# Kernel tuning notes

Measured on AMD Instinct MI355X. Metric: run time of the kernel, lower is better.

The kernel has to match this reference:

```python
"""Hybrid diffusion / flow-matching backbone layer over latent tokens with a context prefix.

Inputs:
  x      (BATCH, SEQ, D_MODEL)      noisy latent tokens (flattened GRID_W-wide latent grid)
  c      (BATCH, D_MODEL)           per-sample conditioning vector (timestep + pooled condition)
  ctx    (BATCH, CTX_LEN, D_MODEL)  context tokens (un-noised prefix, no grid, no position)
  c_ctx  (D_MODEL,)                 learned constant modulation vector for context tokens
  per-layer weights stacked on a leading DEPTH axis.
Output:
  latent stream (BATCH, SEQ, D_MODEL).

Per layer (pre-RMSNorm + adaLN shift/scale/gate on every sub-layer):
  1. macaron half-step SwiGLU FFN (residual weight 1/2)
  2. gated parallel token mixer on one normalised input: one combined input projection split into
     branch A (grouped-query attention, per-head RMS QK-norm, 2-D axial rotary on latent tokens;
     latent queries read latent + context keys in one softmax, context queries read context only)
     and branch B (real part of the 2-D DFT over (positions, group channels) for 4 channel groups,
     latent and context as separate sequences); each branch mapped to D_MODEL, merged with per-channel
     sigmoid gates from the input, then one output projection
  3. macaron half-step SwiGLU FFN (residual weight 1/2)
"""
import jax, jax.numpy as jnp
from jax import lax

D_MODEL = 1024
BATCH = 8
SEQ = 2048
DEPTH = 1

GRID_W = 64
CTX_LEN = 256
HEAD_DIM = 128
N_Q_HEADS = D_MODEL // HEAD_DIM
N_KV_HEADS = N_Q_HEADS // 4
GQA_GROUP = N_Q_HEADS // N_KV_HEADS
Q_WIDTH = N_Q_HEADS * HEAD_DIM
KV_WIDTH = N_KV_HEADS * HEAD_DIM
FOURIER_GROUP = 128
N_FOURIER_GROUPS = 4
FOURIER_WIDTH = N_FOURIER_GROUPS * FOURIER_GROUP
N_BRANCHES = 2
IN_WIDTH = Q_WIDTH + 2 * KV_WIDTH + FOURIER_WIDTH + N_BRANCHES * D_MODEL
D_FF = 2816
Q_BLOCK = 128
AXIS_ROPE_DIM = HEAD_DIM // 2
ROPE_THETA = 10000.0
EPS = 1e-6
N_MOD = 9
ATTN_SCALE = HEAD_DIM ** -0.5


def _rmsnorm(t, g):
    t32 = t.astype(jnp.float32)
    r = t32 * lax.rsqrt(jnp.mean(t32 * t32, axis=-1, keepdims=True) + EPS)
    return (r * g.astype(jnp.float32)).astype(t.dtype)


def _modulate(h, shift, scale):
    return h * (1.0 + scale) + shift


def _adaln(cond, w, b):
    return jax.nn.silu(cond) @ w + b


def _swiglu(h, w_in, w_out):
    gate, up = jnp.split(h @ w_in, 2, axis=-1)
    return (jax.nn.silu(gate) * up) @ w_out


def _axial_rope_tables(n_tokens, dtype):
    rows = n_tokens // GRID_W
    row_ids = jnp.repeat(jnp.arange(rows, dtype=jnp.float32), GRID_W)
    col_ids = jnp.tile(jnp.arange(GRID_W, dtype=jnp.float32), rows)
    inv_freq = ROPE_THETA ** (-jnp.arange(0, AXIS_ROPE_DIM, 2, dtype=jnp.float32) / AXIS_ROPE_DIM)
    ang = jnp.concatenate([row_ids[:, None] * inv_freq, col_ids[:, None] * inv_freq], axis=-1)
    return jnp.cos(ang).astype(dtype), jnp.sin(ang).astype(dtype)


def _apply_rope(t, cos, sin):
    t1, t2 = t[..., :AXIS_ROPE_DIM], t[..., AXIS_ROPE_DIM:]
    c, s = cos[None, :, None, :], sin[None, :, None, :]
    return jnp.concatenate([t1 * c - t2 * s, t2 * c + t1 * s], axis=-1)


def _heads_norm(t, n_heads, g):
    b, n = t.shape[:2]
    return _rmsnorm(t.reshape(b, n, n_heads, HEAD_DIM), g)


def _split_in(p):
    q, k, v, f, ga, gf = jnp.split(
        p,
        [Q_WIDTH, Q_WIDTH + KV_WIDTH, Q_WIDTH + 2 * KV_WIDTH,
         Q_WIDTH + 2 * KV_WIDTH + FOURIER_WIDTH,
         Q_WIDTH + 2 * KV_WIDTH + FOURIER_WIDTH + D_MODEL],
        axis=-1)
    return q, k, v, f, ga, gf


def _attend(q, k, v):
    s = jnp.einsum('bqkgd,bskd->bkgqs', q, k).astype(jnp.float32) * ATTN_SCALE
    p = jax.nn.softmax(s, axis=-1).astype(v.dtype)
    return jnp.einsum('bkgqs,bskd->bqkgd', p, v)


def _latent_attention(q, k, v, k_c, v_c):
    b, n = q.shape[:2]
    k_all = jnp.concatenate([k_c, k], axis=1)
    v_all = jnp.concatenate([v_c, v], axis=1)
    n_blk = n // Q_BLOCK
    qb = q.reshape(b, n_blk, Q_BLOCK, N_KV_HEADS, GQA_GROUP, HEAD_DIM)
    qb = jnp.moveaxis(qb, 1, 0)
    out = lax.map(lambda qblk: _attend(qblk, k_all, v_all), qb)
    return jnp.moveaxis(out, 0, 1).reshape(b, n, Q_WIDTH)


def _context_attention(q_c, k_c, v_c):
    b, n = q_c.shape[:2]
    qg = q_c.reshape(b, n, N_KV_HEADS, GQA_GROUP, HEAD_DIM)
    return _attend(qg, k_c, v_c).reshape(b, n, Q_WIDTH)


def _fourier_mix(f):
    b, n = f.shape[:2]
    fg = f.reshape(b, n, N_FOURIER_GROUPS, FOURIER_GROUP).astype(jnp.float32)
    y = jnp.fft.fft2(fg, axes=(1, 3), norm='ortho').real
    return y.reshape(b, n, FOURIER_WIDTH).astype(f.dtype)


def _merge(y_attn, y_four, ga, gf, w_ab, w_fb, w_o):
    merged = jax.nn.sigmoid(ga) * (y_attn @ w_ab) + jax.nn.sigmoid(gf) * (y_four @ w_fb)
    return merged @ w_o


def setup_inputs(seed: int = 0) -> dict:
    key = jax.random.key(seed)
    ks = jax.random.split(key, 20)
    L = DEPTH

    def w(k, shape, fan_in):
        return jax.random.normal(k, shape, jnp.float32) * fan_in ** -0.5

    def gain(k, shape):
        return 1.0 + 0.05 * jax.random.normal(k, shape, jnp.float32)

    return {
        'x': jax.random.normal(ks[0], (BATCH, SEQ, D_MODEL), jnp.float32),
        'c': jax.random.normal(ks[1], (BATCH, D_MODEL), jnp.float32),
        'ctx': jax.random.normal(ks[2], (BATCH, CTX_LEN, D_MODEL), jnp.float32),
        'c_ctx': jax.random.normal(ks[3], (D_MODEL,), jnp.float32),
        'w_ada': w(ks[4], (L, D_MODEL, N_MOD * D_MODEL), D_MODEL),
        'b_ada': 0.02 * jax.random.normal(ks[5], (L, N_MOD * D_MODEL), jnp.float32),
        'norm_ffn1': gain(ks[6], (L, D_MODEL)),
        'w_ffn1_in': w(ks[7], (L, D_MODEL, 2 * D_FF), D_MODEL),
        'w_ffn1_out': w(ks[8], (L, D_FF, D_MODEL), D_FF),
        'norm_mix': gain(ks[9], (L, D_MODEL)),
        'w_in': w(ks[10], (L, D_MODEL, IN_WIDTH), D_MODEL),
        'q_norm': gain(ks[11], (L, HEAD_DIM)),
        'k_norm': gain(ks[12], (L, HEAD_DIM)),
        'w_attn_branch': w(ks[13], (L, Q_WIDTH, D_MODEL), Q_WIDTH),
        'w_fourier_branch': w(ks[14], (L, FOURIER_WIDTH, D_MODEL), FOURIER_WIDTH),
        'w_out': w(ks[15], (L, D_MODEL, D_MODEL), D_MODEL),
        'norm_ffn2': gain(ks[16], (L, D_MODEL)),
        'w_ffn2_in': w(ks[17], (L, D_MODEL, 2 * D_FF), D_MODEL),
        'w_ffn2_out': w(ks[18], (L, D_FF, D_MODEL), D_FF),
    }


def reference(x, c, ctx, c_ctx, w_ada, b_ada, norm_ffn1, w_ffn1_in, w_ffn1_out, norm_mix,
              w_in, q_norm, k_norm, w_attn_branch, w_fourier_branch, w_out, norm_ffn2,
              w_ffn2_in, w_ffn2_out):
    n_lat = x.shape[1]
    cos, sin = _axial_rope_tables(n_lat, x.dtype)
    for i in range(DEPTH):
        last = i == DEPTH - 1
        mod = _adaln(c, w_ada[i], b_ada[i])[:, None, :]
        mod_c = _adaln(c_ctx, w_ada[i], b_ada[i])
        sh1, sc1, g1, sh2, sc2, g2, sh3, sc3, g3 = jnp.split(mod, N_MOD, axis=-1)
        csh1, csc1, cg1, csh2, csc2, cg2, csh3, csc3, cg3 = jnp.split(mod_c, N_MOD, axis=-1)

        x = x + 0.5 * g1 * _swiglu(_modulate(_rmsnorm(x, norm_ffn1[i]), sh1, sc1),
                                   w_ffn1_in[i], w_ffn1_out[i])
        ctx = ctx + 0.5 * cg1 * _swiglu(_modulate(_rmsnorm(ctx, norm_ffn1[i]), csh1, csc1),
                                        w_ffn1_in[i], w_ffn1_out[i])

        h = _modulate(_rmsnorm(x, norm_mix[i]), sh2, sc2)
        hc = _modulate(_rmsnorm(ctx, norm_mix[i]), csh2, csc2)
        q, k, v, f, ga, gf = _split_in(h @ w_in[i])
        q = _apply_rope(_heads_norm(q, N_Q_HEADS, q_norm[i]), cos, sin)
        k = _apply_rope(_heads_norm(k, N_KV_HEADS, k_norm[i]), cos, sin)
        v = v.reshape(v.shape[0], n_lat, N_KV_HEADS, HEAD_DIM)
        if last:
            k_c, v_c = jnp.split(hc @ w_in[i][:, Q_WIDTH:Q_WIDTH + 2 * KV_WIDTH], 2, axis=-1)
        else:
            q_c, k_c, v_c, f_c, ga_c, gf_c = _split_in(hc @ w_in[i])
        k_c = _heads_norm(k_c, N_KV_HEADS, k_norm[i])
        v_c = v_c.reshape(v_c.shape[0], v_c.shape[1], N_KV_HEADS, HEAD_DIM)

        y_attn = _latent_attention(q, k, v, k_c, v_c)
        mix = _merge(y_attn, _fourier_mix(f), ga, gf,
                     w_attn_branch[i], w_fourier_branch[i], w_out[i])
        if not last:
            q_c = _heads_norm(q_c, N_Q_HEADS, q_norm[i])
            mix_c = _merge(_context_attention(q_c, k_c, v_c), _fourier_mix(f_c), ga_c, gf_c,
                           w_attn_branch[i], w_fourier_branch[i], w_out[i])
            ctx = ctx + cg2 * mix_c
            ctx = ctx + 0.5 * cg3 * _swiglu(_modulate(_rmsnorm(ctx, norm_ffn2[i]), csh3, csc3),
                                            w_ffn2_in[i], w_ffn2_out[i])
        x = x + g2 * mix

        x = x + 0.5 * g3 * _swiglu(_modulate(_rmsnorm(x, norm_ffn2[i]), sh3, sc3),
                                   w_ffn2_in[i], w_ffn2_out[i])
    return x
```

## Files before the change

### kernel.hip

```cpp
#include <hip/hip_runtime.h>
#include <hip/hip_cooperative_groups.h>
#include <hip/hip_bf16.h>
#include <cstdio>
#include <cstdint>
namespace cg = cooperative_groups;

#ifndef MK_MULTI
#define MK_MULTI 0
#endif

#define LAS __attribute__((address_space(3)))
typedef unsigned short bf16_t;
typedef short bf16x8 __attribute__((ext_vector_type(8)));
typedef float f32x4 __attribute__((ext_vector_type(4)));
typedef float f32x16 __attribute__((ext_vector_type(16)));
typedef unsigned u32x4 __attribute__((ext_vector_type(4)));
typedef unsigned u32x2 __attribute__((ext_vector_type(2)));
typedef short s16x4 __attribute__((ext_vector_type(4)));

constexpr int DM = 1024, NB = 8, SEQ = 2048, CTXL = 256, NLAT = NB * SEQ, NCTX = NB * CTXL, NTOK = NLAT + NCTX;
constexpr int DFF = 2816, NMOD = 9 * DM, SKV = CTXL + SEQ;
constexpr float EPS = 1e-6f;

constexpr size_t MiB = 1u << 20;
constexpr size_t WS_MOD = 0, WS_ROPE = 384 * 1024, WS_BAR = 512 * 1024, WS_CNT = WS_BAR + 16384, BAR_BYTES = 16384 + 65536;
constexpr size_t WS_W1IN = 1 * MiB, WS_W1OUT = 12 * MiB, WS_WIN = 18 * MiB, WS_WF = 25 * MiB, WS_WAB = 27 * MiB, WS_WFB = 29 * MiB, WS_WO = 30 * MiB;
constexpr size_t WS_W2IN = 32 * MiB, WS_W2OUT = 43 * MiB, WS_DFT = 49 * MiB, WS_A = 65 * MiB, WS_CTX1 = 101 * MiB, WS_H = 109 * MiB;
constexpr size_t WS_Q = 109 * MiB, WS_K = 141 * MiB, WS_V = 150 * MiB, WS_GA = 159 * MiB, WS_GF = 191 * MiB, WS_FT = 223 * MiB, WS_YF = WS_A, WS_CTX1B = WS_FT, WS_X2 = WS_FT, WS_WFB2 = WS_W1IN, WS_ST3 = WS_CTX1, WS_SW3 = WS_CTX1 + 2 * MiB, WS_END = 255 * MiB;

constexpr int LDS_BYTES = 147456;
constexpr int LDS_MISC = 131072;

__device__ __forceinline__ unsigned cvt_pk_bf16(float lo, float hi) { unsigned r; asm volatile("v_cvt_pk_bf16_f32 %0, %1, %2" : "=v"(r) : "v"(lo), "v"(hi)); return r; }
__device__ __forceinline__ u32x4 pack8(f32x4 a, f32x4 b) { u32x4 w; w.x = cvt_pk_bf16(a[0], a[1]); w.y = cvt_pk_bf16(a[2], a[3]); w.z = cvt_pk_bf16(b[0], b[1]); w.w = cvt_pk_bf16(b[2], b[3]); return w; }
__device__ __forceinline__ void st16_wt(void* p, u32x4 v) {
    asm volatile("global_store_dwordx4 %0, %1, off sc1\n\ts_nop 1" :: "v"(p), "v"(v) : "memory");
}
__device__ __forceinline__ void unpack8(u32x4 w, f32x4& a, f32x4& b) {
    a[0] = __uint_as_float(w.x << 16); a[1] = __uint_as_float(w.x & 0xffff0000u); a[2] = __uint_as_float(w.y << 16); a[3] = __uint_as_float(w.y & 0xffff0000u);
    b[0] = __uint_as_float(w.z << 16); b[1] = __uint_as_float(w.z & 0xffff0000u); b[2] = __uint_as_float(w.w << 16); b[3] = __uint_as_float(w.w & 0xffff0000u); }
__device__ __forceinline__ float bf2f(bf16_t v) { return __uint_as_float((unsigned)v << 16); }
__device__ __forceinline__ bf16_t f2bf(float f) { unsigned u = __float_as_uint(f); return (bf16_t)((u + 0x7fffu + ((u >> 16) & 1u)) >> 16); }
__device__ __forceinline__ float sigmoidf_(float v) { return __builtin_amdgcn_rcpf(1.f + __builtin_amdgcn_exp2f(-1.4426950408889634f * v)); }
__device__ __forceinline__ float wave_sum(float v) {
#pragma unroll
    for (int o = 1; o < 64; o <<= 1) v += __shfl_xor(v, o);
    return v;
}

namespace pg8 {
constexpr int BM = 256, BK = 64, HALF = 128, HTB = HALF * BK * 2, STAGE_BYTES = 8 * HTB, NXCD = 8, WGM = 8;
__host__ __device__ __forceinline__ int lds_byte(int r, int c) { const int st = (r >> 4) * 2 + (c >> 5), rr = r & 15, cc = c & 31, ob = rr * 64 + cc * 2; return st * 1024 + (ob ^ (((ob >> 9) & 1) << 5)); }
__host__ __device__ __forceinline__ void stage_rc(int b, int& R, int& C) { const int st = b / 1024, sb = b % 1024, swz = sb ^ (((sb >> 9) & 1) << 5); R = (st >> 1) * 16 + swz / 64; C = (st & 1) * 32 + (swz % 64) / 2; }
__host__ __device__ __forceinline__ int perm32(int rho) { const int n = rho >> 4, i = rho & 15; return 8 * (i >> 2) + 4 * n + (i & 3); }

struct Unit { int pm, pn, sub; };
enum Kind { K_SWIGLU = 0, K_RES = 1, K_INPROJ = 2, K_FTSWAP = 3, K_CTXKV = 4, K_FOUR2 = 5, K_BRA = 6, K_BRB = 7, K_RESC0 = 8, K_RESC1 = 9 };

struct Sched {
    const bf16_t *A0, *A1, *A2, *B0, *B1, *B2; int nM0, nM1, nM2, nN0, nN1, nN2, k0, k1, k2; int n0, n1, n2; int G, c, K, direct; int kt0, kt1, kt2, ko1, ko2;
    static __device__ __forceinline__ int sel3(int sub, int v0, int v1, int v2) { const int m1 = -(int)(sub == 1), m2 = -(int)(sub == 2); return v0 ^ ((v0 ^ v1) & m1) ^ ((v0 ^ v2) & m2); }
    static __device__ __forceinline__ unsigned long long sel3p(int sub, const void* p0, const void* p1, const void* p2) {
        const unsigned long long v0 = (unsigned long long)p0, v1 = (unsigned long long)p1, v2 = (unsigned long long)p2, m1 = -(unsigned long long)(sub == 1), m2 = -(unsigned long long)(sub == 2);
        return v0 ^ ((v0 ^ v1) & m1) ^ ((v0 ^ v2) & m2); }
    __device__ __forceinline__ bool next(int i, Unit& u) const {
        if (direct == 1) { if (i > 0) return false; const int x = c & 7, s = c >> 3; u.sub = s >> 4; u.pm = s & 7; u.pn = 2 * x + ((s >> 3) & 1); return true; }
        if (direct == 2) {
            if (i > 1 || c >= n0) return false; u.sub = i;
            const int nwg = nM0 * nN0; int wgid; { const int q = nwg / NXCD, r = nwg % NXCD, xcd = c % NXCD, off = c / NXCD; wgid = (xcd < r ? xcd * (q + 1) : r * (q + 1) + (xcd - r) * q) + off; }
            const int nig = WGM * nN0, gid = wgid / nig, fm = gid * WGM, gsz = (nM0 - fm) < WGM ? (nM0 - fm) : WGM;
            u.pm = fm + ((wgid % nig) % gsz); u.pn = (wgid % nig) / gsz; return true; }
        const long L = (long)i * G + c;
        if (L >= n0 + n1 + n2) return false;
        const int sub = (L >= n0) + (L >= n0 + n1); u.sub = sub;
        const int l = (int)L - sel3(sub, 0, n0, n0 + n1), nM = sel3(sub, nM0, nM1, nM2), nN = sel3(sub, nN0, nN1, nN2);
        const int nwg = nM * nN; int wgid; { const int q = nwg / NXCD, r = nwg % NXCD, xcd = l % NXCD, off = l / NXCD; wgid = (xcd < r ? xcd * (q + 1) : r * (q + 1) + (xcd - r) * q) + off; }
        const int nig = WGM * nN, gid = wgid / nig, fm = gid * WGM, gsz = (nM - fm) < WGM ? (nM - fm) : WGM;
        u.pm = fm + ((wgid % nig) % gsz); u.pn = (wgid % nig) / gsz; return true;
    }
    __device__ __forceinline__ const char* aptr(const Unit& u) const { return (const char*)sel3p(u.sub, A0, A1, A2) + (size_t)u.pm * (size_t)(512 * K) + 2 * sel3(u.sub, 0, ko1, ko2); }
    __device__ __forceinline__ const char* bptr(const Unit& u) const { return (const char*)sel3p(u.sub, B0, B1, B2) + (size_t)u.pn * (size_t)(512 * K) + 2 * sel3(u.sub, 0, ko1, ko2); }
    __device__ __forceinline__ int ktiles(const Unit& u) const { return sel3(u.sub, kt0, kt1, kt2); }
    __device__ __forceinline__ int kind(const Unit& u) const { return sel3(u.sub, k0, k1, k2); }
};

struct Epi {
    unsigned char* ws; float* out; const float* x; const float* ctx; int res_mode; const float* kg; const float* ng; const LAS float* rs;
    template <bool PERM> __device__ __forceinline__ void run(f32x4 (&acc)[2][2][4][2], const Unit& u, int kind, int wr, int wc, int fr_in, int fq_in) const {
        int fr = fr_in, fq = fq_in; asm volatile("" : "+v"(fr), "+v"(fq));
        const int rowt = u.pm * 256 + wr * 64 + fr;
        const int cw = wc * 32 + 8 * fq;
        if (kind == K_SWIGLU) {
            bf16_t* H = (bf16_t*)(ws + WS_H);
            const bool fn = (res_mode == 3);
            f32x4 sg[2], su[2];
            if (fn) { const float* sw = (const float*)(ws + WS_SW3) + (u.pm >> 3) * (2 * DFF) + u.pn * 256 + cw;
#pragma unroll
                for (int n = 0; n < 2; ++n) { sg[n] = *(const f32x4*)(sw + 4 * n); su[n] = *(const f32x4*)(sw + 128 + 4 * n); } }
#pragma unroll
            for (int ai = 0; ai < 2; ++ai)
#pragma unroll
                for (int m = 0; m < 4; ++m) {
                    const int row = rowt + ai * 128 + m * 16; f32x4 h[2];
                    const float rstd = fn ? rs[row & 2047] : 1.f;
#pragma unroll
                    for (int n = 0; n < 2; ++n) { f32x4 g = acc[ai][0][m][n], up = acc[ai][1][m][n]; if (fn) { g = g * rstd + sg[n]; up = up * rstd + su[n]; }
#pragma unroll
                        for (int e = 0; e < 4; ++e) h[n][e] = g[e] * sigmoidf_(g[e]) * up[e]; }
                    *(u32x4*)(H + (size_t)row * DFF + u.pn * 128 + cw) = pack8(h[0], h[1]);
                }
        } else if (kind == K_RES || kind == K_RESC0 || kind == K_RESC1) {
            const float* mod = (const float*)(ws + WS_MOD);
            const bool isctx = kind != K_RES, nobase = kind == K_RESC1;
            const bool in_bf = (res_mode != 0), out_bf = (res_mode == 1) || (res_mode == 0 && !isctx);
            const float* basef = isctx ? ctx : x; float* dstf = isctx ? (float*)(ws + (nobase ? WS_CTX1B : WS_CTX1)) : out;
            const bf16_t* baseb = res_mode == 1 ? (const bf16_t*)out : (const bf16_t*)(ws + WS_X2); bf16_t* dstb = res_mode == 0 ? (bf16_t*)out : (bf16_t*)(ws + WS_X2);
            const int gate_off = res_mode == 0 ? 2 * DM : (res_mode == 1 ? 5 * DM : 8 * DM); const float coef = res_mode == 1 ? 1.f : 0.5f;
            const int mrow = isctx ? 8 : (u.pm >> 3);
            const float* gp = mod + mrow * NMOD + gate_off + u.pn * 256 + cw;
            f32x4 gv[2][2], gg[2][2];
#pragma unroll
            for (int bj = 0; bj < 2; ++bj)
#pragma unroll
                for (int n = 0; n < 2; ++n) { gv[bj][n] = *(const f32x4*)(gp + bj * 128 + 4 * n) * coef; gg[bj][n] = gv[bj][n];
                    if (res_mode == 1) gg[bj][n] = *(const f32x4*)(ng + u.pn * 256 + cw + bj * 128 + 4 * n) * (*(const f32x4*)(mod + mrow * NMOD + 7 * DM + u.pn * 256 + cw + bj * 128 + 4 * n) + 1.0f); }
#pragma unroll
            for (int ai = 0; ai < 2; ++ai) {
                f32x4 bv[4][2][2];
#pragma unroll
                for (int m = 0; m < 4; ++m) { const size_t off = (size_t)(rowt + ai * 128 + m * 16) * DM + u.pn * 256 + cw;
#pragma unroll
                    for (int bj = 0; bj < 2; ++bj) {
                        if (in_bf) unpack8(__builtin_nontemporal_load((const u32x4*)(baseb + off + bj * 128)), bv[m][bj][0], bv[m][bj][1]);
                        else if (nobase) { bv[m][bj][0] = (f32x4){0.f, 0.f, 0.f, 0.f}; bv[m][bj][1] = bv[m][bj][0]; }
                        else { bv[m][bj][0] = __builtin_nontemporal_load((const f32x4*)(basef + off + bj * 128)); bv[m][bj][1] = __builtin_nontemporal_load((const f32x4*)(basef + off + bj * 128 + 4)); } } }
#pragma unroll
                for (int m = 0; m < 4; ++m) { const size_t off = (size_t)(rowt + ai * 128 + m * 16) * DM + u.pn * 256 + cw; float ss = 0.f;
#pragma unroll
                    for (int bj = 0; bj < 2; ++bj) { const f32x4 v0 = bv[m][bj][0] + gv[bj][0] * acc[ai][bj][m][0], v1 = bv[m][bj][1] + gv[bj][1] * acc[ai][bj][m][1];
                        if (out_bf) *(u32x4*)(dstb + off + bj * 128) = pack8(v0, v1);
                        else { *(f32x4*)(dstf + off + bj * 128) = v0; *(f32x4*)(dstf + off + bj * 128 + 4) = v1; }
                        if (res_mode == 1) {
                            *(u32x4*)((bf16_t*)(ws + WS_A) + off + bj * 128) = pack8(v0 * gg[bj][0], v1 * gg[bj][1]);
                            ss += (v0[0] * v0[0] + v0[1] * v0[1]) + (v0[2] * v0[2] + v0[3] * v0[3]) + (v1[0] * v1[0] + v1[1] * v1[1]) + (v1[2] * v1[2] + v1[3] * v1[3]); } }
                    if (res_mode == 1) { ss += __shfl_xor(ss, 16); ss += __shfl_xor(ss, 32);
                        if (fq == 0) ((float*)(ws + WS_ST3))[(size_t)(rowt + ai * 128 + m * 16) * 16 + u.pn * 4 + wc] = ss; } }
            }
        } else if (kind == K_INPROJ || kind == K_CTXKV) {
            bf16_t* dstb; int ld, rowadd, colb; bool sig = false;
            if (kind == K_INPROJ) {
                const int pn = u.pn;
                if (pn < 4) { dstb = (bf16_t*)(ws + WS_Q); ld = DM; rowadd = 0; colb = pn * 256; }
                else if (pn < 6) { dstb = (bf16_t*)(ws + (pn == 4 ? WS_K : WS_V)); ld = 256; rowadd = 256 * ((u.pm >> 3) + 1); colb = 0; }
                else if (pn < 10) { dstb = (bf16_t*)(ws + WS_GA); ld = DM; rowadd = 0; colb = (pn - 6) * 256; sig = true; }
                else { dstb = (bf16_t*)(ws + WS_GF); ld = DM; rowadd = 0; colb = (pn - 10) * 256; sig = true; }
            } else { dstb = (bf16_t*)(ws + (u.pn == 0 ? WS_K : WS_V)); ld = 256; rowadd = u.pm * (SKV - CTXL); colb = 0; }
#pragma unroll
            for (int ai = 0; ai < 2; ++ai)
#pragma unroll
                for (int m = 0; m < 4; ++m) {
                    const int row = rowt + ai * 128 + m * 16 + rowadd;
#pragma unroll
                    for (int bj = 0; bj < 2; ++bj) { f32x4 a = acc[ai][bj][m][0], b = acc[ai][bj][m][1];
                        if (sig) {
#pragma unroll
                            for (int e = 0; e < 4; ++e) { a[e] = sigmoidf_(a[e]); b[e] = sigmoidf_(b[e]); } }
                        *(u32x4*)(dstb + (size_t)row * ld + colb + bj * 128 + cw) = pack8(a, b); }
                }
            const bool isk = (kind == K_INPROJ) ? (u.pn == 4) : (u.pn == 0);
            if (isk) {
                asm volatile("s_waitcnt vmcnt(0)" ::: "memory"); __builtin_amdgcn_s_barrier(); asm volatile("" ::: "memory");
                const float* rt = (const float*)(ws + WS_ROPE); const bool rope = (kind == K_INPROJ);
                const int lane = fq * 16 + fr, wid = wr * 4 + wc, l16 = lane & 15;
                const f32x4 g1 = *(const f32x4*)(kg + 4 * l16), g2 = *(const f32x4*)(kg + 64 + 4 * l16);
#pragma unroll 4
                for (int it = 0; it < 16; ++it) { const int item = it * 32 + wid * 4 + (lane >> 4), r = item >> 1, hd = item & 1;
                    bf16_t* hp = dstb + (size_t)(u.pm * 256 + r + rowadd) * 256 + hd * 128 + 4 * l16;
                    const u32x2 w1 = *(const u32x2*)hp, w2 = *(const u32x2*)(hp + 64);
                    f32x4 t1 = {__uint_as_float(w1.x << 16), __uint_as_float(w1.x & 0xffff0000u), __uint_as_float(w1.y << 16), __uint_as_float(w1.y & 0xffff0000u)};
                    f32x4 t2 = {__uint_as_float(w2.x << 16), __uint_as_float(w2.x & 0xffff0000u), __uint_as_float(w2.y << 16), __uint_as_float(w2.y & 0xffff0000u)};
                    float ss = (t1[0] * t1[0] + t1[1] * t1[1]) + (t1[2] * t1[2] + t1[3] * t1[3]) + (t2[0] * t2[0] + t2[1] * t2[1]) + (t2[2] * t2[2] + t2[3] * t2[3]);
                    ss += __shfl_xor(ss, 1); ss += __shfl_xor(ss, 2); ss += __shfl_xor(ss, 4); ss += __shfl_xor(ss, 8);
                    const float rstd = 1.0f / sqrtf(ss * (1.0f / 128.0f) + EPS);
                    t1 = t1 * rstd * g1; t2 = t2 * rstd * g2;
                    if (rope) { const int n = ((u.pm & 7) * 256 + r); const int pos = l16 < 8 ? (n >> 6) : (n & 63); const float* rp = rt + 2 * (pos * 32 + ((4 * l16) & 31));
                        const f32x4 c0 = *(const f32x4*)rp, c1 = *(const f32x4*)(rp + 4); f32x4 o1, o2;
                        o1[0] = t1[0] * c0[0] - t2[0] * c0[1]; o2[0] = t2[0] * c0[0] + t1[0] * c0[1]; o1[1] = t1[1] * c0[2] - t2[1] * c0[3]; o2[1] = t2[1] * c0[2] + t1[1] * c0[3];
                        o1[2] = t1[2] * c1[0] - t2[2] * c1[1]; o2[2] = t2[2] * c1[0] + t1[2] * c1[1]; o1[3] = t1[3] * c1[2] - t2[3] * c1[3]; o2[3] = t2[3] * c1[2] + t1[3] * c1[3];
                        t1 = o1; t2 = o2; }
                    u32x2 q1, q2; q1.x = cvt_pk_bf16(t1[0], t1[1]); q1.y = cvt_pk_bf16(t1[2], t1[3]); q2.x = cvt_pk_bf16(t2[0], t2[1]); q2.y = cvt_pk_bf16(t2[2], t2[3]);
                    *(u32x2*)hp = q1; *(u32x2*)(hp + 64) = q2; }
            }
        } else if (kind == K_FTSWAP) {
            bf16_t* FT = (bf16_t*)(ws + WS_FT);
#pragma unroll
            for (int ai = 0; ai < 2; ++ai)
#pragma unroll
                for (int m = 0; m < 4; ++m) {
                    const int j = rowt + ai * 128 + m * 16; const int cs = j >> 9, g = (j >> 7) & 3, mm = j & 127;
#pragma unroll
                    for (int bj = 0; bj < 2; ++bj) { const int t0 = u.pn * 256 + bj * 128 + cw; const int b = t0 >> 11, n = t0 & 2047;
                        *(u32x4*)(FT + ((size_t)((b * 4 + g) * 128 + mm)) * 4096 + cs * 2048 + n) = pack8(acc[ai][bj][m][0], acc[ai][bj][m][1]); }
                }
        } else if (kind == K_FOUR2) {
            bf16_t* YF = (bf16_t*)(ws + WS_YF);
            unsigned* flag = (unsigned*)(ws + WS_CNT) + (size_t)(u.pm * 16 + u.pn) * 64;
            const int lane = fq * 16 + fr, wid = wr * 4 + wc;
            if (u.sub == 0) {
#pragma unroll
                for (int ai = 0; ai < 2; ++ai)
#pragma unroll
                    for (int m = 0; m < 4; ++m) { const int k = rowt + ai * 128 + m * 16;
#pragma unroll
                        for (int bj = 0; bj < 2; ++bj) { const int c = u.pn * 256 + bj * 128 + cw; const int b = c >> 9, cc = c & 511;
                            st16_wt(YF + (size_t)(b * SEQ + k) * 1024 + 512 + cc, pack8(acc[ai][bj][m][0], acc[ai][bj][m][1])); } }
                asm volatile("s_waitcnt vmcnt(0)" ::: "memory");
                if (lane == 0) __hip_atomic_fetch_add(flag, 1u, __ATOMIC_RELAXED, __HIP_MEMORY_SCOPE_AGENT);
            } else {
                if (wid == 0) { unsigned sp = 0;
                    while ((unsigned)__builtin_amdgcn_readfirstlane(__hip_atomic_load(flag, __ATOMIC_RELAXED, __HIP_MEMORY_SCOPE_AGENT)) < 8u) { __builtin_amdgcn_s_sleep(2); if (++sp > (1u << 13)) break; }
                    __builtin_amdgcn_fence(__ATOMIC_ACQUIRE, "agent"); asm volatile("s_waitcnt vmcnt(0)" ::: "memory"); }
                asm volatile("" ::: "memory"); __builtin_amdgcn_s_barrier(); asm volatile("" ::: "memory");
#pragma unroll
                for (int ai = 0; ai < 2; ++ai) {
                    u32x4 pc[4][2];
#pragma unroll
                    for (int m = 0; m < 4; ++m) { const int k = rowt + ai * 128 + m * 16;
#pragma unroll
                        for (int bj = 0; bj < 2; ++bj) { const int c = u.pn * 256 + bj * 128 + cw; const int b = c >> 9, cc = c & 511;
                            pc[m][bj] = __builtin_nontemporal_load((const u32x4*)(YF + (size_t)(b * SEQ + k) * 1024 + 512 + cc)); } }
#pragma unroll
                    for (int m = 0; m < 4; ++m) { const int k = rowt + ai * 128 + m * 16;
#pragma unroll
                        for (int bj = 0; bj < 2; ++bj) { const int c = u.pn * 256 + bj * 128 + cw; const int b = c >> 9, cc = c & 511; f32x4 p0, p1; unpack8(pc[m][bj], p0, p1);
                            *(u32x4*)(YF + (size_t)(b * SEQ + k) * 1024 + cc) = pack8(p0 + acc[ai][bj][m][0], p1 + acc[ai][bj][m][1]); } }
                }
            }
        } else {
            bf16_t* GA = (bf16_t*)(ws + WS_GA); const bf16_t* GF = (const bf16_t*)(ws + WS_GF);
#pragma unroll
            for (int ai = 0; ai < 2; ++ai) {
                u32x4 ra[4][2], rf[4][2];
#pragma unroll
                for (int m = 0; m < 4; ++m) { const size_t off = (size_t)(rowt + ai * 128 + m * 16) * DM + u.pn * 256 + cw;
#pragma unroll
                    for (int bj = 0; bj < 2; ++bj) { if (kind == K_BRA) { rf[m][bj] = *(const u32x4*)(GF + off + bj * 128); ra[m][bj] = __builtin_nontemporal_load((const u32x4*)(GA + off + bj * 128)); } else { rf[m][bj] = __builtin_nontemporal_load((const u32x4*)(GF + off + bj * 128)); ra[m][bj] = rf[m][bj]; } } }
#pragma unroll
                for (int m = 0; m < 4; ++m) { const size_t off = (size_t)(rowt + ai * 128 + m * 16) * DM + u.pn * 256 + cw;
#pragma unroll
                    for (int bj = 0; bj < 2; ++bj) { f32x4 g0, g1; unpack8(rf[m][bj], g0, g1);
                        if (kind == K_BRA) { f32x4 a0, a1; unpack8(ra[m][bj], a0, a1);
#pragma unroll
                            for (int e = 0; e < 4; ++e) { acc[ai][bj][m][0][e] *= a0[e] * __builtin_amdgcn_rcpf(g0[e]); acc[ai][bj][m][1][e] *= a1[e] * __builtin_amdgcn_rcpf(g1[e]); } }
                        else *(u32x4*)(GA + off + bj * 128) = pack8(g0 * acc[ai][bj][m][0], g1 * acc[ai][bj][m][1]); } }
            }
        }
    }
};

template <bool ALIGN_EPI, bool SP2, bool PERM = true>
__device__ __forceinline__ void gemm_phase(LAS unsigned char* lds, const Sched& S, const Epi& E, const int tid) {
    const int wid = __builtin_amdgcn_readfirstlane(tid >> 6), lane = tid & 63, wr = wid >> 2, wc = wid & 3, fr = lane & 15, fq = lane >> 4;
    const int K = S.K;
    unsigned voffA[2], voffB[2];
#pragma unroll
    for (int i = 0; i < 2; ++i) { int R, C; stage_rc(tid * 16 + i * 8192, R, C); const int Rb = PERM ? ((R & ~31) + perm32(R & 31)) : R;
        voffA[i] = (unsigned)(R * K + C) * 2u; voffB[i] = (unsigned)(Rb * K + C) * 2u; }
    const size_t kstep = (size_t)(BK * 2);
    const size_t hstep = (size_t)HALF * K * 2;
    const unsigned ldsw = (unsigned)wid * 1024u;
    const int aoff = lds_byte(wr * 64 + fr, fq * 8), boff = lds_byte(wc * 32 + fr, fq * 8);
#define PG8_SA(b, h) (((b) * 2 + (h)) * HTB)
#define PG8_SB(b, h) ((4 + (b) * 2 + (h)) * HTB)
#define PG8_STAGE(bufoff, gbase, voff) do { _Pragma("unroll") for (int _i = 0; _i < 2; ++_i) \
        __builtin_amdgcn_global_load_lds((const unsigned*)((const char*)(gbase) + (voff)[_i]), (LAS unsigned*)(lds + (bufoff) + ldsw + _i * 8192), 16, 0, 0); } while (0)
#define PG8_LDA(dst, b, h) do { _Pragma("unroll") for (int m = 0; m < 4; ++m) _Pragma("unroll") for (int k = 0; k < 2; ++k) dst[m][k] = *(const LAS bf16x8*)(lds + PG8_SA(b, h) + aoff + m * 2048 + k * 1024); } while (0)
#define PG8_LDB(dst, b, h) do { _Pragma("unroll") for (int n = 0; n < 2; ++n) _Pragma("unroll") for (int k = 0; k < 2; ++k) dst[n][k] = *(const LAS bf16x8*)(lds + PG8_SB(b, h) + boff + n * 2048 + k * 1024); } while (0)
#define PG8_MMA(ai, bj, At, Bt) do { __builtin_amdgcn_s_setprio(1); _Pragma("unroll") for (int m = 0; m < 4; ++m) _Pragma("unroll") for (int n = 0; n < 2; ++n) _Pragma("unroll") for (int k = 0; k < 2; ++k) \
        acc[ai][bj][m][n] = __builtin_amdgcn_mfma_f32_16x16x32_bf16(Bt[n][k], At[m][k], acc[ai][bj][m][n], 0, 0, 0); __builtin_amdgcn_s_setprio(0); } while (0)
#define PG8_WAIT_V(n) asm volatile("s_waitcnt vmcnt(" #n ")" ::: "memory")
#define PG8_WAIT_L(n) asm volatile("s_waitcnt lgkmcnt(" #n ")" ::: "memory")
#define PG8_BAR __builtin_amdgcn_s_barrier()
#define PG8_SCHED __builtin_amdgcn_sched_barrier(0)
    Unit cur, nxt; int ui = 0;
    if (!S.next(0, cur)) return;
    f32x4 acc[2][2][4][2];
#pragma unroll
    for (int a = 0; a < 2; ++a)
#pragma unroll
        for (int b = 0; b < 2; ++b)
#pragma unroll
            for (int m = 0; m < 4; ++m)
#pragma unroll
                for (int n = 0; n < 2; ++n) acc[a][b][m][n] = (f32x4){0.f, 0.f, 0.f, 0.f};
    bf16x8 At[4][2], B0[2][2], B1[2][2];
    const char* cA = S.aptr(cur); const char* cB = S.bptr(cur);
    if constexpr (SP2) {
        PG8_STAGE(PG8_SB(0, 0), cB, voffB); PG8_STAGE(PG8_SB(0, 1), cB + hstep, voffB); PG8_STAGE(PG8_SA(0, 0), cA, voffA); PG8_STAGE(PG8_SA(0, 1), cA + hstep, voffA);
        if (wr == 1) PG8_BAR;
        PG8_WAIT_V(2); PG8_BAR;
        PG8_STAGE(PG8_SB(1, 0), cB + kstep, voffB); PG8_STAGE(PG8_SA(1, 0), cA + kstep, voffA); PG8_STAGE(PG8_SB(1, 1), cB + hstep + kstep, voffB);
        PG8_WAIT_V(6); PG8_BAR;
    } else {
        PG8_STAGE(PG8_SB(0, 0), cB, voffB); PG8_STAGE(PG8_SA(0, 0), cA, voffA); PG8_STAGE(PG8_SB(0, 1), cB + hstep, voffB); PG8_STAGE(PG8_SA(0, 1), cA + hstep, voffA);
        if (wr == 1) PG8_BAR;
        PG8_WAIT_V(4); PG8_BAR;
        PG8_STAGE(PG8_SB(1, 0), cB + kstep, voffB); PG8_STAGE(PG8_SA(1, 0), cA + kstep, voffA); PG8_STAGE(PG8_SB(1, 1), cB + hstep + kstep, voffB);
        PG8_WAIT_V(6); PG8_BAR;
    }
    for (;;) {
        const bool has_next = S.next(ui + 1, nxt); const int nt = S.ktiles(cur);
        const char* nA = has_next ? S.aptr(nxt) : cA; const char* nB = has_next ? S.bptr(nxt) : cB;
        for (int t = 0; t < nt; t += 2) {
            const bool last = (t == nt - 2);
            const char* a1 = cA + (size_t)(t + 1) * kstep;
            const char* a2 = last ? nA : cA + (size_t)(t + 2) * kstep; const char* b2 = last ? nB : cB + (size_t)(t + 2) * kstep;
            const char* a3 = a2 + kstep; const char* b3 = b2 + kstep;
            if constexpr (SP2) {
            PG8_LDB(B0, 0, 0); PG8_LDB(B1, 0, 1); PG8_SCHED; PG8_LDA(At, 0, 0); PG8_STAGE(PG8_SA(1, 1), a1 + hstep, voffA);
            PG8_WAIT_V(8); PG8_WAIT_L(0); PG8_BAR; PG8_MMA(0, 0, At, B0); PG8_MMA(0, 1, At, B1); PG8_BAR; PG8_SCHED;
// ... 377 lines not shown
        const float* mp = mod + mrow * NMOD;
#pragma unroll
        for (int j = 0; j < 4; ++j) { const int c = 4 * lane + 256 * j; const f32x4 g = *(const f32x4*)(gain + c), sh = *(const f32x4*)(mp + sh_off + c), sc = *(const f32x4*)(mp + sc_off + c);
            const f32x4 o = (v[j] * rstd) * g * (sc + 1.0f) + sh; u32x2 w; w.x = cvt_pk_bf16(o[0], o[1]); w.y = cvt_pk_bf16(o[2], o[3]);
            *(u32x2*)(A + (size_t)r * DM + c) = w; }
    }
}

__device__ __forceinline__ void fix_head(bf16_t* hp, const float* g, const float* ropetab, int n, bool rope, int lane) {
    float t1 = bf2f(hp[lane]), t2 = bf2f(hp[lane + 64]);
    const float rstd = 1.0f / sqrtf(wave_sum(t1 * t1 + t2 * t2) * (1.0f / 128.0f) + EPS);
    t1 = t1 * rstd * g[lane]; t2 = t2 * rstd * g[lane + 64];
    float o1 = t1, o2 = t2;
    if (rope) { const int pos = lane < 32 ? (n >> 6) : (n & 63); const float c = ropetab[2 * (pos * 32 + (lane & 31))], s = ropetab[2 * (pos * 32 + (lane & 31)) + 1]; o1 = t1 * c - t2 * s; o2 = t2 * c + t1 * s; }
    hp[lane] = f2bf(o1); hp[lane + 64] = f2bf(o2);
}
__device__ __forceinline__ void fixup_phase(unsigned char* ws, const float* q_norm, const float* k_norm, int gw, int NGW, int lane) {
    bf16_t* Q = (bf16_t*)(ws + WS_Q); bf16_t* Kb = (bf16_t*)(ws + WS_K); const float* rt = (const float*)(ws + WS_ROPE);
    for (int r = gw; r < NTOK; r += NGW) {
        if (r < NLAT) { const int b = r >> 11, n = r & 2047;
            for (int h = 0; h < 8; ++h) fix_head(Q + (size_t)r * DM + h * 128, q_norm, rt, n, true, lane);
            for (int h = 0; h < 2; ++h) fix_head(Kb + (size_t)(b * SKV + CTXL + n) * 256 + h * 128, k_norm, rt, n, true, lane);
        } else { const int rc = r - NLAT, b = rc >> 8, n = rc & 255;
            for (int h = 0; h < 2; ++h) fix_head(Kb + (size_t)(b * SKV + n) * 256 + h * 128, k_norm, rt, 0, false, lane); }
    }
}

constexpr int NSTEPS = 15;
__host__ __device__ constexpr bool sync_after(int st) { return !(st == 7 || st == 9); }

__global__ void __launch_bounds__(512, 2) mk_fwd(Params p) {
    extern __shared__ __attribute__((aligned(16))) unsigned char lds_raw[];
    LAS unsigned char* lds = (LAS unsigned char*)lds_raw;
    const int G = gridDim.x, c = blockIdx.x, NGW = G * 8;
    const int lo = p.st_lo, hi = p.st_hi;
    unsigned char* const ws = p.ws;
    const float* const mod = (const float*)(ws + WS_MOD);
    bf16_t* const Abuf = (bf16_t*)(ws + WS_A);
#define IN(k) (lo <= (k) && (k) < hi)
    volatile LAS unsigned* bst = (volatile LAS unsigned*)(lds + LDS_MISC + 12288);
    if (threadIdx.x < 2) bst[threadIdx.x] = 0u;
    __syncthreads();
    XcdBarrier gbar; gbar.bar = (unsigned*)(ws + WS_BAR); gbar.x = 0; gbar.st = bst;
    if (hi - lo > 1) gbar = xcd_barrier_post((unsigned*)(ws + WS_BAR), bst);
    if (hi < 0) cg::this_grid().sync();
#define SEAM(k) do { if (IN(k) && IN((k) + 1)) { if (sync_after(k)) xcd_barrier(gbar); else { __syncthreads(); } } } while (0)
#define TIDS() int tid = threadIdx.x; asm volatile("" : "+v"(tid)); const int lane = tid & 63, wave = __builtin_amdgcn_readfirstlane(tid >> 6), gw = c * 8 + wave; (void)lane; (void)gw
#define GEMM1P(PRM, KK, a, b, nm, nn, kd, rm) do { const pg8::Sched S{(a), nullptr, nullptr, (b), nullptr, nullptr, (nm), 1, 1, (nn), 1, 1, (kd), (kd), (kd), (nm) * (nn), 0, 0, G, c, (KK), 0, (KK) / 64, (KK) / 64, (KK) / 64, 0, 0}; \
        const pg8::Epi E{ws, p.out, p.x, p.ctx, (rm), p.k_norm, p.norm_ffn2, (const LAS float*)(lds + LDS_MISC)}; pg8::gemm_phase<true, true, PRM>(lds, S, E, tid); } while (0)
#define GEMM1(KK, a, b, nm, nn, kd, rm) GEMM1P(true, KK, a, b, nm, nn, kd, rm)
    if (IN(0)) { TIDS(); prep_phase(p, lds, tid, lane, wave, G); }
    SEAM(0);
    if (IN(1)) { TIDS(); norm_phase<false>(p.x, p.ctx, nullptr, NTOK, p.norm_ffn1, mod, 0 * DM, 1 * DM, Abuf, gw, NGW, lane); }
    SEAM(1);
    if (IN(2)) { TIDS(); GEMM1(1024, Abuf, (const bf16_t*)(ws + WS_W1IN), NTOK / 256, 22, pg8::K_SWIGLU, 0);
        constexpr int NBUSY = (NTOK / 256) * 22 - 6 * 256;
        int t2 = threadIdx.x; asm volatile("" : "+v"(t2)); const int w2 = __builtin_amdgcn_readfirstlane(t2 >> 6);
        if (G == 256 && c >= NBUSY) late_weights(p, lds, t2, t2 & 63, (c - NBUSY) * 8 + w2, (256 - NBUSY) * 8);
        else if (G != 256) late_weights(p, lds, t2, t2 & 63, c * 8 + w2, NGW); }
    SEAM(2);
    if (IN(3)) { TIDS();
        const bf16_t* Hc = (const bf16_t*)(ws + WS_H) + (size_t)NLAT * DFF;
        const pg8::Sched S{(const bf16_t*)(ws + WS_H), Hc, Hc, (const bf16_t*)(ws + WS_W1OUT), (const bf16_t*)(ws + WS_W1OUT), (const bf16_t*)(ws + WS_W1OUT),
                           64, 8, 8, 4, 4, 4, pg8::K_RES, pg8::K_RESC0, pg8::K_RESC1, 256, 32, 32, G, c, DFF, 0, 44, 22, 22, 0, DFF / 2};
        const pg8::Epi E{ws, p.out, p.x, p.ctx, 0, p.k_norm, p.norm_ffn2, (const LAS float*)(lds + LDS_MISC)}; pg8::gemm_phase<true, true>(lds, S, E, tid); }
    SEAM(3);
    if (IN(4)) { TIDS(); norm_phase<true>(p.out, (const float*)(ws + WS_CTX1), (const float*)(ws + WS_CTX1B), NTOK, p.norm_mix, mod, 3 * DM, 4 * DM, Abuf, gw, NGW, lane); }
    SEAM(4);
    if (IN(5)) { TIDS();
        const pg8::Sched S{Abuf, (const bf16_t*)(ws + WS_WF), Abuf + (size_t)NLAT * DM, (const bf16_t*)(ws + WS_WIN), Abuf, (const bf16_t*)(ws + WS_WIN) + (size_t)1024 * DM,
                           64, 4, 8, 14, 64, 2, pg8::K_INPROJ, pg8::K_FTSWAP, pg8::K_CTXKV, 64 * 14, 256, 16, G, c, 1024, 0, 16, 16, 16, 0, 0};
        const pg8::Epi E{ws, p.out, p.x, p.ctx, 0, p.k_norm, p.norm_ffn2, (const LAS float*)(lds + LDS_MISC)}; pg8::gemm_phase<true, true>(lds, S, E, tid);
        if (G == 256 && c >= 144) {
            int t2 = threadIdx.x; asm volatile("" : "+v"(t2)); const int lane = t2 & 63;
            const int w2 = (c - 144) * 8 + __builtin_amdgcn_readfirstlane(t2 >> 6), nw2 = 112 * 8;
            for (int r = w2; r < 32 * 88; r += nw2) { const int kb = r / 88, n0 = (r % 88) * 64; const int isup = n0 >= DFF, j = isup ? n0 - DFF : n0;
                transpose_item(p.w_ffn2_in, 1024, 2 * DFF, (bf16_t*)(ws + WS_W2IN), kb, n0, 256 * (j >> 7) + (j & 127) + 128 * isup, lane); }
            for (int r = w2; r < 88 * 16; r += nw2) { const int kb = r >> 4, n0 = (r & 15) * 64; transpose_item(p.w_ffn2_out, DFF, 1024, (bf16_t*)(ws + WS_W2OUT), kb, n0, n0, lane); }
            for (int r = w2; r < 2 * 16 * 16; r += nw2) { const int hf = r >> 8, q = r & 255, kb = q >> 4, n0 = (q & 15) * 64;
                transpose_item(p.w_fb, 512, 1024, (bf16_t*)(ws + WS_WFB2) + hf * 512, kb, n0, n0, lane, 1024); }
        } }
    if (IN(5) && IN(7)) xcd_barrier(gbar);
    if (IN(7)) { TIDS();
        const pg8::Sched S{(const bf16_t*)(ws + WS_DFT), (const bf16_t*)(ws + WS_DFT), nullptr, (const bf16_t*)(ws + WS_FT), (const bf16_t*)(ws + WS_FT), nullptr, 8, 8, 1, 16, 16, 1, pg8::K_FOUR2, pg8::K_FOUR2, pg8::K_FOUR2, 128, 128, 0, G, c, 4096, 1, 32, 32, 32, 2048, 0};
        const pg8::Epi E{ws, p.out, p.x, p.ctx, 0, p.k_norm, p.norm_ffn2, (const LAS float*)(lds + LDS_MISC)}; pg8::gemm_phase<true, true>(lds, S, E, tid); }
    SEAM(7);
    if (IN(8)) { TIDS();
        const int x = c & 7, s = c >> 3; const int j0 = 2 * s; int nj = 2; asm volatile("" : "+s"(nj));
#pragma unroll 1
        for (int i = 0; i < nj; ++i) { const int j = j0 + i, kvh = j >> 5, h = kvh * 4 + ((j >> 3) & 3), qb = j & 7;
            att::bf16* Qb = (att::bf16*)(ws + WS_Q) + (size_t)(x * SEQ + qb * 256) * DM + h * 128;
            const att::bf16* Kh = (const att::bf16*)(ws + WS_K) + (size_t)x * SKV * 256 + kvh * 128;
            const att::bf16* Vh = (const att::bf16*)(ws + WS_V) + (size_t)x * SKV * 256 + kvh * 128;
            const int tu = tid;
            att::attn_unit(Qb, Kh, Vh, Qb, SKV, (char*)lds_raw, tu, p.q_norm, (const float*)(ws + WS_ROPE), qb * 256); }
        {
            int t2 = threadIdx.x; asm volatile("" : "+v"(t2)); const int ln = t2 & 63, wv = __builtin_amdgcn_readfirstlane(t2 >> 6);
            const bf16_t* W2 = (const bf16_t*)(ws + WS_W2IN); float* sw3 = (float*)(ws + WS_SW3);
            for (int n = c * 8 + wv; n < 2 * DFF; n += NGW) {
                const u32x4 w0 = *(const u32x4*)(W2 + (size_t)n * DM + 8 * ln), w1 = *(const u32x4*)(W2 + (size_t)n * DM + 512 + 8 * ln);
                f32x4 a0, a1, a2, a3; unpack8(w0, a0, a1); unpack8(w1, a2, a3);
#pragma unroll
                for (int b = 0; b < 8; ++b) { const float* sh = mod + b * NMOD + 6 * DM + 8 * ln;
                    const f32x4 s0 = *(const f32x4*)sh, s1 = *(const f32x4*)(sh + 4), s2 = *(const f32x4*)(sh + 512), s3 = *(const f32x4*)(sh + 516);
                    const f32x4 pr = a0 * s0 + a1 * s1 + a2 * s2 + a3 * s3; const float d = wave_sum((pr[0] + pr[1]) + (pr[2] + pr[3]));
                    if (ln == 0) sw3[b * (2 * DFF) + n] = d; }
            }
        }
    }
    SEAM(8);
    if (IN(9)) { TIDS();
        const pg8::Sched S{(const bf16_t*)(ws + WS_Q), (const bf16_t*)(ws + WS_YF), nullptr, (const bf16_t*)(ws + WS_WAB), (const bf16_t*)(ws + WS_WFB2), nullptr,
                           64, 64, 1, 4, 4, 1, pg8::K_BRA, pg8::K_BRB, pg8::K_BRB, 256, 256, 0, G, c, 1024, 2, 16, 8, 16, 0, 0};
        const pg8::Epi E{ws, p.out, p.x, p.ctx, 0, p.k_norm, p.norm_ffn2, (const LAS float*)(lds + LDS_MISC)}; pg8::gemm_phase<true, true>(lds, S, E, tid); }
    SEAM(9);
    SEAM(10);
    if (IN(11)) { TIDS(); GEMM1(1024, (const bf16_t*)(ws + WS_GA), (const bf16_t*)(ws + WS_WO), 64, 4, pg8::K_RES, 1); }
    if (IN(11) && IN(13)) xcd_barrier(gbar);
    if (IN(13)) { TIDS();
        {
            LAS float* rs = (LAS float*)(lds + LDS_MISC); const float* st3 = (const float*)(ws + WS_ST3) + (size_t)(c & 7) * 2048 * 16;
            for (int r = tid; r < 2048; r += 512) { const f32x4* sp = (const f32x4*)(st3 + (size_t)r * 16); const f32x4 q = (sp[0] + sp[1]) + (sp[2] + sp[3]);
                rs[r] = 1.0f / sqrtf(((q[0] + q[1]) + (q[2] + q[3])) * (1.0f / DM) + EPS); }
            __syncthreads();
        }
        GEMM1(1024, Abuf, (const bf16_t*)(ws + WS_W2IN), 64, 22, pg8::K_SWIGLU, 3); }
    SEAM(13);
    if (IN(14)) { TIDS(); GEMM1(DFF, (const bf16_t*)(ws + WS_H), (const bf16_t*)(ws + WS_W2OUT), 64, 4, pg8::K_RES, 2); }
#undef IN
#undef SEAM
#undef TIDS
#undef GEMM1
#undef GEMM1P
}

extern "C" void kernel_launch(void* const* d_in, const int* in_sizes, int n_in, void* d_out, int out_size, void* d_ws, size_t ws_size, hipStream_t stream) {
    static int grid = 0;
    if (grid == 0) {
        if (n_in != 19 || out_size != NLAT * DM || ws_size < WS_END) { fprintf(stderr, "kernel_launch: unexpected shapes (n_in %d out %d ws %zu)\n", n_in, out_size, ws_size); grid = -1; return; }
        int dev = 0, cus = 0, per_cu = 0;
        hipGetDevice(&dev); hipDeviceGetAttribute(&cus, hipDeviceAttributeMultiprocessorCount, dev);
        if (hipFuncSetAttribute((const void*)mk_fwd, hipFuncAttributeMaxDynamicSharedMemorySize, LDS_BYTES) != hipSuccess) { fprintf(stderr, "kernel_launch: hipFuncSetAttribute failed\n"); grid = -1; return; }
        hipOccupancyMaxActiveBlocksPerMultiprocessor(&per_cu, (const void*)mk_fwd, 512, LDS_BYTES);
        (void)hipGetLastError();
        if (cus != 256 || per_cu < 1) fprintf(stderr, "kernel_launch: note: cus %d per_cu %d (built for 256 x 1)\n", cus, per_cu);
        grid = 256;
    }
    if (grid < 0) return;
    Params p{};
    const float** pp = (const float**)&p;
    for (int i = 0; i < 19; ++i) pp[i] = (const float*)d_in[i];
    p.out = (float*)d_out; p.ws = (unsigned char*)d_ws;
    if (hipMemsetAsync((char*)d_ws + WS_BAR, 0, BAR_BYTES, stream) != hipSuccess) { fprintf(stderr, "kernel_launch: memset failed\n"); return; }
#if MK_MULTI
    int lo = 0;
    for (int st = 0; st < NSTEPS; ++st) {
        if (sync_after(st) || st == NSTEPS - 1) { p.st_lo = lo; p.st_hi = st + 1; hipLaunchKernelGGL(mk_fwd, dim3(grid), dim3(512), LDS_BYTES, stream, p); lo = st + 1; }
    }
#else
    p.st_lo = 0; p.st_hi = NSTEPS;
    void* args[] = {&p};
    hipError_t e = hipLaunchCooperativeKernel((const void*)mk_fwd, dim3(grid), dim3(512), args, LDS_BYTES, stream);
    if (e != hipSuccess) fprintf(stderr, "cooperative launch failed: %s\n", hipGetErrorString(e));
#endif
}
```

Baseline: 1.211 ms.

## Exploit DFT symmetry to halve the Fourier position-axis GEMM

```diff
diff --git a/kernel.hip b/kernel.hip
--- a/kernel.hip
+++ b/kernel.hip
@@ -54,7 +54,7 @@
 __host__ __device__ __forceinline__ void stage_rc(int b, int& R, int& C) { const int st = b / 1024, sb = b % 1024, swz = sb ^ (((sb >> 9) & 1) << 5); R = (st >> 1) * 16 + swz / 64; C = (st & 1) * 32 + (swz % 64) / 2; }
 __host__ __device__ __forceinline__ int perm32(int rho) { const int n = rho >> 4, i = rho & 15; return 8 * (i >> 2) + 4 * n + (i & 3); }
 
-struct Unit { int pm, pn, sub; };
+struct Unit { int pm, pn, sub, q; };
 enum Kind { K_SWIGLU = 0, K_RES = 1, K_INPROJ = 2, K_FTSWAP = 3, K_CTXKV = 4, K_FOUR2 = 5, K_BRA = 6, K_BRB = 7, K_RESC0 = 8, K_RESC1 = 9 };
 
 struct Sched {
@@ -64,7 +64,8 @@
         const unsigned long long v0 = (unsigned long long)p0, v1 = (unsigned long long)p1, v2 = (unsigned long long)p2, m1 = -(unsigned long long)(sub == 1), m2 = -(unsigned long long)(sub == 2);
         return v0 ^ ((v0 ^ v1) & m1) ^ ((v0 ^ v2) & m2); }
     __device__ __forceinline__ bool next(int i, Unit& u) const {
-        if (direct == 1) { if (i > 0) return false; const int x = c & 7, s = c >> 3; u.sub = s >> 4; u.pm = s & 7; u.pn = 2 * x + ((s >> 3) & 1); return true; }
+        u.q = 0;
+        if (direct == 1) { if (i > 0) return false; const int x = c & 7, s = c >> 3, r = s & 7; u.sub = 0; u.q = s >> 3; u.pm = r & 3; u.pn = 2 * x + (r >> 2); return true; }
         if (direct == 2) {
             if (i > 1 || c >= n0) return false; u.sub = i;
             const int nwg = nM0 * nN0; int wgid; { const int q = nwg / NXCD, r = nwg % NXCD, xcd = c % NXCD, off = c / NXCD; wgid = (xcd < r ? xcd * (q + 1) : r * (q + 1) + (xcd - r) * q) + off; }
@@ -78,8 +79,8 @@
         const int nig = WGM * nN, gid = wgid / nig, fm = gid * WGM, gsz = (nM - fm) < WGM ? (nM - fm) : WGM;
         u.pm = fm + ((wgid % nig) % gsz); u.pn = (wgid % nig) / gsz; return true;
     }
-    __device__ __forceinline__ const char* aptr(const Unit& u) const { return (const char*)sel3p(u.sub, A0, A1, A2) + (size_t)u.pm * (size_t)(512 * K) + 2 * sel3(u.sub, 0, ko1, ko2); }
-    __device__ __forceinline__ const char* bptr(const Unit& u) const { return (const char*)sel3p(u.sub, B0, B1, B2) + (size_t)u.pn * (size_t)(512 * K) + 2 * sel3(u.sub, 0, ko1, ko2); }
+    __device__ __forceinline__ const char* aptr(const Unit& u) const { return (const char*)sel3p(u.sub, A0, A1, A2) + (size_t)u.pm * (size_t)(512 * K) + 2 * sel3(u.sub, 0, ko1, ko2) + (direct == 1 ? 2048 * u.q : 0); }
+    __device__ __forceinline__ const char* bptr(const Unit& u) const { return (const char*)sel3p(u.sub, B0, B1, B2) + (size_t)u.pn * (size_t)(512 * K) + 2 * sel3(u.sub, 0, ko1, ko2) + (direct == 1 ? 2048 * u.q : 0); }
     __device__ __forceinline__ int ktiles(const Unit& u) const { return sel3(u.sub, kt0, kt1, kt2); }
     __device__ __forceinline__ int kind(const Unit& u) const { return sel3(u.sub, k0, k1, k2); }
 };
@@ -204,38 +205,39 @@
                 }
         } else if (kind == K_FOUR2) {
             bf16_t* YF = (bf16_t*)(ws + WS_YF);
-            unsigned* flag = (unsigned*)(ws + WS_CNT) + (size_t)(u.pm * 16 + u.pn) * 64;
-            const int lane = fq * 16 + fr, wid = wr * 4 + wc;
-            if (u.sub == 0) {
-#pragma unroll
-                for (int ai = 0; ai < 2; ++ai)
+            unsigned* flag = (unsigned*)(ws + WS_CNT) + (size_t)((u.pm * 16 + u.pn) * 4) * 64;
+            const int lane = fq * 16 + fr, wid = wr * 4 + wc, role = u.q;
+#define F2_WAIT(w) do { if (wid == 0) { unsigned sp_ = 0; while ((unsigned)__builtin_amdgcn_readfirstlane(__hip_atomic_load((w), __ATOMIC_RELAXED, __HIP_MEMORY_SCOPE_AGENT)) < 8u) { __builtin_amdgcn_s_sleep(2); if (++sp_ > (1u << 13)) break; } } } while (0)
+            if (role == 1 || role == 3) {
+                F2_WAIT(flag + (role == 1 ? 0 : 64)); if (role == 3) F2_WAIT(flag + 128);
+                if (wid == 0) { __builtin_amdgcn_fence(__ATOMIC_ACQUIRE, "agent"); asm volatile("s_waitcnt vmcnt(0)" ::: "memory"); }
+                asm volatile("" ::: "memory"); __builtin_amdgcn_s_barrier(); asm volatile("" ::: "memory");
+            }
+#pragma unroll
+            for (int ai = 0; ai < 2; ++ai) {
+                u32x4 t01[4][2], t2[4][2];
+                if (role == 1 || role == 3) {
 #pragma unroll
                     for (int m = 0; m < 4; ++m) { const int k = rowt + ai * 128 + m * 16;
 #pragma unroll
                         for (int bj = 0; bj < 2; ++bj) { const int c = u.pn * 256 + bj * 128 + cw; const int b = c >> 9, cc = c & 511;
-                            st16_wt(YF + (size_t)(b * SEQ + k) * 1024 + 512 + cc, pack8(acc[ai][bj][m][0], acc[ai][bj][m][1])); } }
-                asm volatile("s_waitcnt vmcnt(0)" ::: "memory");
-                if (lane == 0) __hip_atomic_fetch_add(flag, 1u, __ATOMIC_RELAXED, __HIP_MEMORY_SCOPE_AGENT);
-            } else {
-                if (wid == 0) { unsigned sp = 0;
-                    while ((unsigned)__builtin_amdgcn_readfirstlane(__hip_atomic_load(flag, __ATOMIC_RELAXED, __HIP_MEMORY_SCOPE_AGENT)) < 8u) { __builtin_amdgcn_s_sleep(2); if (++sp > (1u << 13)) break; }
-                    __builtin_amdgcn_fence(__ATOMIC_ACQUIRE, "agent"); asm volatile("s_waitcnt vmcnt(0)" ::: "memory"); }
-                asm volatile("" ::: "memory"); __builtin_amdgcn_s_barrier(); asm volatile("" ::: "memory");
-#pragma unroll
-                for (int ai = 0; ai < 2; ++ai) {
-                    u32x4 pc[4][2];
-#pragma unroll
-                    for (int m = 0; m < 4; ++m) { const int k = rowt + ai * 128 + m * 16;
-#pragma unroll
-                        for (int bj = 0; bj < 2; ++bj) { const int c = u.pn * 256 + bj * 128 + cw; const int b = c >> 9, cc = c & 511;
-                            pc[m][bj] = __builtin_nontemporal_load((const u32x4*)(YF + (size_t)(b * SEQ + k) * 1024 + 512 + cc)); } }
-#pragma unroll
-                    for (int m = 0; m < 4; ++m) { const int k = rowt + ai * 128 + m * 16;
-#pragma unroll
-                        for (int bj = 0; bj < 2; ++bj) { const int c = u.pn * 256 + bj * 128 + cw; const int b = c >> 9, cc = c & 511; f32x4 p0, p1; unpack8(pc[m][bj], p0, p1);
-                            *(u32x4*)(YF + (size_t)(b * SEQ + k) * 1024 + cc) = pack8(p0 + acc[ai][bj][m][0], p1 + acc[ai][bj][m][1]); } }
+                            t01[m][bj] = __builtin_nontemporal_load((const u32x4*)(YF + (size_t)(b * SEQ + k) * 1024 + 512 + cc));
+                            if (role == 3) t2[m][bj] = __builtin_nontemporal_load((const u32x4*)(YF + (size_t)(b * SEQ + 1024 + k) * 1024 + 512 + cc)); else t2[m][bj] = t01[m][bj]; } }
                 }
+#pragma unroll
+                for (int m = 0; m < 4; ++m) { const int k = rowt + ai * 128 + m * 16;
+#pragma unroll
+                    for (int bj = 0; bj < 2; ++bj) { const int c = u.pn * 256 + bj * 128 + cw; const int b = c >> 9, cc = c & 511;
+                        bf16_t* t01p = YF + (size_t)(b * SEQ + k) * 1024 + 512 + cc; bf16_t* t2p = YF + (size_t)(b * SEQ + 1024 + k) * 1024 + 512 + cc;
+                        if (role == 0) st16_wt(t01p, pack8(acc[ai][bj][m][0], acc[ai][bj][m][1]));
+                        else if (role == 2) st16_wt(t2p, pack8(acc[ai][bj][m][0], acc[ai][bj][m][1]));
+                        else if (role == 1) { f32x4 p0, p1; unpack8(t01[m][bj], p0, p1); st16_wt(t01p, pack8(p0 + acc[ai][bj][m][0], p1 + acc[ai][bj][m][1])); }
+                        else { f32x4 c0, c1, s0, s1; unpack8(t01[m][bj], c0, c1); unpack8(t2[m][bj], s0, s1); s0 = s0 + acc[ai][bj][m][0]; s1 = s1 + acc[ai][bj][m][1];
+                            *(u32x4*)(YF + (size_t)(b * SEQ + k) * 1024 + cc) = pack8(c0 + s0, c1 + s1);
+                            if (k != 0) *(u32x4*)(YF + (size_t)(b * SEQ + SEQ - k) * 1024 + cc) = pack8(c0 - s0, c1 - s1); } } }
             }
+            if (role != 3) { asm volatile("s_waitcnt vmcnt(0)" ::: "memory"); if (lane == 0) __hip_atomic_fetch_add(flag + (role == 0 ? 0 : (role == 1 ? 64 : 128)), 1u, __ATOMIC_RELAXED, __HIP_MEMORY_SCOPE_AGENT); }
+#undef F2_WAIT
         } else {
             bf16_t* GA = (bf16_t*)(ws + WS_GA); const bf16_t* GF = (const bf16_t*)(ws + WS_GF);
 #pragma unroll
@@ -779,7 +781,15 @@
         } }
     if (IN(5) && IN(7)) xcd_barrier(gbar);
     if (IN(7)) { TIDS();
-        const pg8::Sched S{(const bf16_t*)(ws + WS_DFT), (const bf16_t*)(ws + WS_DFT), nullptr, (const bf16_t*)(ws + WS_FT), (const bf16_t*)(ws + WS_FT), nullptr, 8, 8, 1, 16, 16, 1, pg8::K_FOUR2, pg8::K_FOUR2, pg8::K_FOUR2, 128, 128, 0, G, c, 4096, 1, 32, 32, 32, 2048, 0};
+        {
+            const bf16_t* FTp = (const bf16_t*)(ws + WS_FT); bf16_t* YFp = (bf16_t*)(ws + WS_YF);
+            for (int j = gw; j < 4096; j += NGW) { const bf16_t* src = FTp + (size_t)j * 4096 + 32 * lane; float acc_ = 0.f;
+#pragma unroll
+                for (int q4 = 0; q4 < 4; ++q4) { f32x4 a0, a1; unpack8(*(const u32x4*)(src + 8 * q4), a0, a1); acc_ += (a0[0] - a0[1]) + (a0[2] - a0[3]) + (a1[0] - a1[1]) + (a1[2] - a1[3]); }
+                const float tot = wave_sum(acc_) * (1.0f / 512.0f);
+                if (lane == 0) YFp[(size_t)((j >> 9) * SEQ + 1024) * 1024 + (j & 511)] = f2bf(tot); }
+        }
+        const pg8::Sched S{(const bf16_t*)(ws + WS_DFT), nullptr, nullptr, (const bf16_t*)(ws + WS_FT), nullptr, nullptr, 4, 1, 1, 16, 1, 1, pg8::K_FOUR2, pg8::K_FOUR2, pg8::K_FOUR2, 256, 0, 0, G, c, 4096, 1, 16, 16, 16, 0, 0};
         const pg8::Epi E{ws, p.out, p.x, p.ctx, 0, p.k_norm, p.norm_ffn2, (const LAS float*)(lds + LDS_MISC)}; pg8::gemm_phase<true, true>(lds, S, E, tid); }
     SEAM(7);
     if (IN(8)) { TIDS();
```

Result: no change. 1.205 ms (-0.5%).
